# Optimization experiments

Measured on AMD Instinct MI355X. Metric: run time of the kernel, lower is better.

The kernel has to match this reference:

```python
"""Hybrid bidirectional encoder layer stack (parallel gated branches), applied to two request groups with shared weights.

Each layer: adaLN-modulated RMSNorm -> ONE combined input projection whose columns are partitioned into
  branch A (windowed GQA, +-128 tokens, per-head sink logit, ALiBi): q, k, v, SiLU gate path
  branch B (multi-head latent attention, DeepSeek-V3 style, decoupled rotary key): q latent, kv latent, rotary key, SiLU gate path
  merge gates: one per-channel sigmoid gate (D_MODEL wide) per branch.
Each branch output * silu(gate path) is projected to D_MODEL, the two are merged by the sigmoid gates,
then one output projection; residual add scaled by the adaLN gate. One final RMSNorm.

Inputs:  x_prompt (BATCH, SEQ, D_MODEL), x_sample (DEC_BATCH, DEC_SEQ, D_MODEL),
         c_prompt (BATCH, D_MODEL), c_sample (DEC_BATCH, D_MODEL), weights stacked over DEPTH.
Outputs: (y_prompt (BATCH, SEQ, D_MODEL), y_sample (DEC_BATCH, DEC_SEQ, D_MODEL)).
"""
import jax
import jax.numpy as jnp
from jax import lax

D_MODEL = 1024
BATCH = 4
SEQ = 4096
DEPTH = 1
DEC_BATCH = 2
DEC_SEQ = 16384

HEAD_DIM = 64
A_HEADS = D_MODEL // 128
A_KV_HEADS = 2
A_GROUP = A_HEADS // A_KV_HEADS
A_WIDTH = A_HEADS * HEAD_DIM
A_KV_WIDTH = A_KV_HEADS * HEAD_DIM
WINDOW = 128
BLOCK = 128
B_HEADS = D_MODEL // 128
Q_LORA = 3 * D_MODEL // 8
KV_LORA = D_MODEL // 4
NOPE_DIM = 64
ROPE_DIM = 32
V_DIM = 64
B_WIDTH = B_HEADS * V_DIM
ROPE_THETA = 10000.0
EPS = 1e-6

IN_WIDTHS = (A_WIDTH, A_KV_WIDTH, A_KV_WIDTH, A_WIDTH, Q_LORA, KV_LORA, ROPE_DIM, B_WIDTH, 2 * D_MODEL)
IN_SPLITS = tuple(sum(IN_WIDTHS[: i + 1]) for i in range(len(IN_WIDTHS) - 1))
D_IN = sum(IN_WIDTHS)


def rms_norm(x, gain):
    x32 = x.astype(jnp.float32)
    y = x32 * lax.rsqrt(jnp.mean(x32 * x32, axis=-1, keepdims=True) + EPS)
    return (y * gain.astype(jnp.float32)).astype(x.dtype)


def alibi_slopes(n):
    start = 2.0 ** (-8.0 / n)
    return start ** jnp.arange(1, n + 1, dtype=jnp.float32)


def rope_tables(S, dtype):
    inv = 1.0 / (ROPE_THETA ** (jnp.arange(0, ROPE_DIM, 2, dtype=jnp.float32) / ROPE_DIM))
    ang = jnp.arange(S, dtype=jnp.float32)[:, None] * inv[None, :]
    return jnp.cos(ang).astype(dtype), jnp.sin(ang).astype(dtype)


def apply_rope(x, cos, sin):
    x1, x2 = jnp.split(x, 2, axis=-1)
    return jnp.concatenate([x1 * cos - x2 * sin, x1 * sin + x2 * cos], axis=-1)


def windowed_gqa(q, k, v, sink):
    """Bidirectional banded GQA: |t - s| <= WINDOW, ALiBi penalty, per-head sink logit.
    q (B,S,A_WIDTH), k/v (B,S,A_KV_WIDTH), sink (A_HEADS,) -> (B,S,A_WIDTH)."""
    B, S, _ = q.shape
    nb = S // BLOCK
    q = q.reshape(B, nb, BLOCK, A_KV_HEADS, A_GROUP, HEAD_DIM) * (HEAD_DIM ** -0.5)
    pad = ((0, 0), (BLOCK, BLOCK), (0, 0), (0, 0))
    kp = jnp.pad(k.reshape(B, S, A_KV_HEADS, HEAD_DIM), pad).reshape(B, nb + 2, BLOCK, A_KV_HEADS, HEAD_DIM)
    vp = jnp.pad(v.reshape(B, S, A_KV_HEADS, HEAD_DIM), pad).reshape(B, nb + 2, BLOCK, A_KV_HEADS, HEAD_DIM)
    kb = jnp.concatenate([kp[:, :-2], kp[:, 1:-1], kp[:, 2:]], axis=2)
    vb = jnp.concatenate([vp[:, :-2], vp[:, 1:-1], vp[:, 2:]], axis=2)
    s = jnp.einsum("bnqhgd,bnkhd->bnhgqk", q, kb).astype(jnp.float32)
    qi = jnp.arange(BLOCK)
    kj = jnp.arange(3 * BLOCK)
    rel = kj[None, :] - BLOCK - qi[:, None]
    kpos = jnp.arange(nb)[:, None] * BLOCK - BLOCK + kj[None, :]
    valid = (jnp.abs(rel) <= WINDOW)[None] & ((kpos >= 0) & (kpos < S))[:, None, :]
    dist = jnp.abs(rel).astype(jnp.float32)
    bias = (-alibi_slopes(A_HEADS)[:, None, None] * dist[None]).reshape(A_KV_HEADS, A_GROUP, BLOCK, 3 * BLOCK)
    s = jnp.where(valid[None, :, None, None], s + bias[None, None], -1e30)
    sink_l = sink.astype(jnp.float32).reshape(A_KV_HEADS, A_GROUP)[None, None, :, :, None, None]
    m = jnp.maximum(jnp.max(s, axis=-1, keepdims=True), sink_l)
    p = jnp.exp(s - m)
    denom = jnp.sum(p, axis=-1, keepdims=True) + jnp.exp(sink_l - m)
    p = (p / denom).astype(vb.dtype)
    o = jnp.einsum("bnhgqk,bnkhd->bnqhgd", p, vb)
    return o.reshape(B, S, A_WIDTH)


def mla(cq, ckv, kr, g_q, w_uq, g_kv, w_ukv):
    """Multi-head latent attention, bidirectional, swept over 128-query blocks.
    cq (B,S,Q_LORA), ckv (B,S,KV_LORA), kr (B,S,ROPE_DIM) -> (B,S,B_WIDTH)."""
    B, S, _ = cq.shape
    nb = S // BLOCK
    q = (rms_norm(cq, g_q) @ w_uq).reshape(B, S, B_HEADS, NOPE_DIM + ROPE_DIM)
    q_nope, q_rope = q[..., :NOPE_DIM], q[..., NOPE_DIM:]
    kv = (rms_norm(ckv, g_kv) @ w_ukv).reshape(B, S, B_HEADS, NOPE_DIM + V_DIM)
    k_nope, v = kv[..., :NOPE_DIM], kv[..., NOPE_DIM:]
    cos, sin = rope_tables(S, cq.dtype)
    q_rope = apply_rope(q_rope, cos[:, None, :], sin[:, None, :])
    k_rope = apply_rope(kr, cos, sin)
    scale = (NOPE_DIM + ROPE_DIM) ** -0.5
    q = jnp.concatenate([q_nope, q_rope], axis=-1) * scale
    k = jnp.concatenate([k_nope, jnp.broadcast_to(k_rope[:, :, None, :], (B, S, B_HEADS, ROPE_DIM))], axis=-1)
    qb = q.reshape(B, nb, BLOCK, B_HEADS, NOPE_DIM + ROPE_DIM).transpose(1, 0, 2, 3, 4)

    def attend(q_blk):
        s = jnp.einsum("bqhd,bkhd->bhqk", q_blk, k).astype(jnp.float32)
        p = jax.nn.softmax(s, axis=-1).astype(v.dtype)
        return jnp.einsum("bhqk,bkhd->bqhd", p, v)

    o = lax.map(attend, qb)
    return o.transpose(1, 0, 2, 3, 4).reshape(B, S, B_WIDTH)


def encoder_layer(x, c, w_ada, b_ada, g_norm, w_in, g_q, w_uq, g_kv, w_ukv, sink, w_oa, w_ob, w_out):
    mod = jax.nn.silu(c) @ w_ada + b_ada
    shift, scale, gate_res = jnp.split(mod, 3, axis=-1)
    h = rms_norm(x, g_norm) * (1.0 + scale[:, None, :]) + shift[:, None, :]
    proj = h @ w_in
    qa, ka, va, za, cq, ckv, kr, zb, gm = jnp.split(proj, IN_SPLITS, axis=-1)
    ya = windowed_gqa(qa, ka, va, sink) * jax.nn.silu(za)
    yb = mla(cq, ckv, kr, g_q, w_uq, g_kv, w_ukv) * jax.nn.silu(zb)
    ga, gb = jnp.split(jax.nn.sigmoid(gm), 2, axis=-1)
    merged = ga * (ya @ w_oa) + gb * (yb @ w_ob)
    return x + gate_res[:, None, :] * (merged @ w_out)


def setup_inputs(seed: int = 0) -> dict:
    key = jax.random.key(seed)
    ks = jax.random.split(key, 20)
    f32 = jnp.float32
    nrm = lambda k, shape, s: jax.random.normal(k, shape, f32) * s
    return {
        "x_prompt": nrm(ks[0], (BATCH, SEQ, D_MODEL), 1.0),
        "x_sample": nrm(ks[1], (DEC_BATCH, DEC_SEQ, D_MODEL), 1.0),
        "c_prompt": nrm(ks[2], (BATCH, D_MODEL), 1.0),
        "c_sample": nrm(ks[3], (DEC_BATCH, D_MODEL), 1.0),
        "w_ada": nrm(ks[4], (DEPTH, D_MODEL, 3 * D_MODEL), 0.5 * D_MODEL ** -0.5),
        "b_ada": nrm(ks[5], (DEPTH, 3 * D_MODEL), 0.01),
        "g_norm": 1.0 + nrm(ks[6], (DEPTH, D_MODEL), 0.01),
        "w_in": nrm(ks[7], (DEPTH, D_MODEL, D_IN), D_MODEL ** -0.5),
        "g_q": 1.0 + nrm(ks[8], (DEPTH, Q_LORA), 0.01),
        "w_uq": nrm(ks[9], (DEPTH, Q_LORA, B_HEADS * (NOPE_DIM + ROPE_DIM)), Q_LORA ** -0.5),
        "g_kv": 1.0 + nrm(ks[10], (DEPTH, KV_LORA), 0.01),
        "w_ukv": nrm(ks[11], (DEPTH, KV_LORA, B_HEADS * (NOPE_DIM + V_DIM)), KV_LORA ** -0.5),
        "sink": nrm(ks[12], (DEPTH, A_HEADS), 0.5),
        "w_oa": nrm(ks[13], (DEPTH, A_WIDTH, D_MODEL), A_WIDTH ** -0.5),
        "w_ob": nrm(ks[14], (DEPTH, B_WIDTH, D_MODEL), B_WIDTH ** -0.5),
        "w_out": nrm(ks[15], (DEPTH, D_MODEL, D_MODEL), D_MODEL ** -0.5),
        "g_final": 1.0 + nrm(ks[16], (D_MODEL,), 0.01),
    }


def reference(x_prompt, x_sample, c_prompt, c_sample, w_ada, b_ada, g_norm, w_in, g_q, w_uq, g_kv, w_ukv,
              sink, w_oa, w_ob, w_out, g_final):
    def trunk(x, c):
        for l in range(DEPTH):
            x = encoder_layer(x, c, w_ada[l], b_ada[l], g_norm[l], w_in[l], g_q[l], w_uq[l], g_kv[l], w_ukv[l],
                              sink[l], w_oa[l], w_ob[l], w_out[l])
        return rms_norm(x, g_final)

    y_prompt = trunk(x_prompt, c_prompt)
    y_sample = trunk(x_sample, c_sample)
    return (y_prompt, y_sample)
```

## Files before the change

### kernel.hip

```cpp
#include <hip/hip_runtime.h>
#include <hip/hip_cooperative_groups.h>
#include <cstdio>
#include <cstdint>
namespace cg = cooperative_groups;

#ifndef MK_N_LAUNCHES
#define MK_N_LAUNCHES 1
#endif

constexpr int DM = 1024;
constexpr int NB_P = 4, S_P = 4096, NB_S = 2, S_S = 16384;
constexpr int M_P = NB_P * S_P, M_S = NB_S * S_S, M = M_P + M_S;
constexpr int D_IN = 4512, N_IN = 4608;
constexpr int NBATCH = NB_P + NB_S;
constexpr float EPS = 1e-6f;
constexpr float LOG2E = 1.4426950408889634f;
constexpr float QA_SCALE = 0.125f * LOG2E;
constexpr float QB_SCALE = 0.10206207261596575f * LOG2E;

constexpr size_t MiB = 1u << 20;
constexpr size_t WS_MOD = 0;
constexpr size_t MOD_BYTES = (size_t)NBATCH * 3 * DM * 4;
constexpr size_t WS_KMAX = WS_MOD + MOD_BYTES;
constexpr size_t WS_BAR = 80 * 1024;
constexpr size_t ZERO_BYTES = 128 * 1024;
constexpr size_t WS_ROPE = 128 * 1024;
constexpr size_t WS_WIN = WS_ROPE + 2 * MiB;
constexpr size_t WS_WUQ = WS_WIN + (size_t)N_IN * DM * 2;
constexpr size_t WS_WUKV = WS_WUQ + (size_t)768 * 384 * 2;
constexpr size_t WS_WOA = WS_WUKV + (size_t)1024 * 256 * 2;
constexpr size_t WS_WOB = WS_WOA + (size_t)1024 * 512 * 2;
constexpr size_t WS_WOUT = WS_WOB + (size_t)1024 * 512 * 2;
constexpr size_t WS_RSQ = WS_WOUT + (size_t)1024 * 1024 * 2;
constexpr size_t WS_RSKV = WS_RSQ + (size_t)M * 4;
static_assert(WS_RSKV + (size_t)M * 4 <= 20 * MiB, "small region");
constexpr size_t WS_R1 = 20 * MiB;
constexpr size_t WS_R2 = WS_R1 + 96 * MiB;
constexpr size_t WS_R3 = WS_R2 + 72 * MiB;
constexpr size_t WS_R4 = WS_R3 + 96 * MiB;
constexpr size_t WS_KN = WS_R4 + 72 * MiB;
constexpr size_t WS_VB = WS_KN + 48 * MiB;
constexpr size_t WS_KR = WS_VB + 48 * MiB;
constexpr size_t WS_END = WS_KR + 3 * MiB;

typedef unsigned short bf16_t;
typedef short bf16x8 __attribute__((ext_vector_type(8)));
typedef short s16x4 __attribute__((ext_vector_type(4)));
typedef float f32x4 __attribute__((ext_vector_type(4)));
typedef float f32x2 __attribute__((ext_vector_type(2)));
typedef float f32x16 __attribute__((ext_vector_type(16)));
typedef unsigned u32x4 __attribute__((ext_vector_type(4)));
typedef unsigned u32x2 __attribute__((ext_vector_type(2)));
#define LAS __attribute__((address_space(3)))

__device__ __forceinline__ unsigned cvt_pk_bf16(float lo, float hi) { unsigned r; asm volatile("v_cvt_pk_bf16_f32 %0, %1, %2" : "=v"(r) : "v"(lo), "v"(hi)); return r; }
__device__ __forceinline__ float bf_lo(unsigned w) { return __uint_as_float(w << 16); }
__device__ __forceinline__ float bf_hi(unsigned w) { return __uint_as_float(w & 0xffff0000u); }
__device__ __forceinline__ float sigmoidf_fast(float v) { return __builtin_amdgcn_rcpf(1.0f + __builtin_amdgcn_exp2f(-v * LOG2E)); }
__device__ __forceinline__ float wave_sum(float v) {
#pragma unroll
    for (int o = 1; o < 64; o <<= 1) v += __shfl_xor(v, o);
    return v;
}
__device__ __forceinline__ int batch_of_row(int row) { return row < M_P ? (row >> 12) : NB_P + ((row - M_P) >> 14); }
__device__ __forceinline__ int pos_of_row(int row) { return row < M_P ? (row & (S_P - 1)) : ((row - M_P) & (S_S - 1)); }

namespace pg8 {
constexpr int BM = 256, BK = 64, HALF = 128, HTB = HALF * BK * 2, STAGE_BYTES = 8 * HTB, NXCD = 8, WGM = 8;
__host__ __device__ __forceinline__ int lds_byte(int r, int c) { const int st = (r >> 4) * 2 + (c >> 5), rr = r & 15, cc = c & 31, ob = rr * 64 + cc * 2; return st * 1024 + (ob ^ (((ob >> 9) & 1) << 5)); }
__host__ __device__ __forceinline__ void stage_rc(int b, int& R, int& C) { const int st = b / 1024, sb = b % 1024, swz = sb ^ (((sb >> 9) & 1) << 5); R = (st >> 1) * 16 + swz / 64; C = (st & 1) * 32 + (swz % 64) / 2; }
__host__ __device__ __forceinline__ int perm32(int rho) { const int n = rho >> 4, i = rho & 15; return 8 * (i >> 2) + 4 * n + (i & 3); }

struct Unit { int pm, pn; };
struct Gemm { const bf16_t* A; const bf16_t* Bt; int M, N, K, lda; };

struct StaticOrder {
// ... 72 lines not shown
        if constexpr (ALIGN_EPI) { if (wr == 0) PG8_BAR; }
        E(acc, cur, wr, wc, fr, fq);
        if (!has_next) break;
#pragma unroll
        for (int a = 0; a < 2; ++a)
#pragma unroll
            for (int b = 0; b < 2; ++b)
#pragma unroll
                for (int m = 0; m < 4; ++m)
#pragma unroll
                    for (int n = 0; n < 2; ++n) acc[a][b][m][n] = (f32x4){0.f, 0.f, 0.f, 0.f};
        cur = nxt; cA = nA; cB = nB; ++ui;
        if constexpr (ALIGN_EPI) { if (wr == 1) PG8_BAR; }
    }
    PG8_WAIT_V(0);
    if constexpr (!ALIGN_EPI) { if (wr == 0) PG8_BAR; }
    PG8_BAR;
#undef PG8_SA
#undef PG8_SB
#undef PG8_STAGE
#undef PG8_LDA
#undef PG8_LDB
#undef PG8_MMA
#undef PG8_WAIT_V
#undef PG8_WAIT_L
#undef PG8_BAR
#undef PG8_SCHED
}

typedef const f32x4 (&AccRef)[2][2][4][2];
__device__ __forceinline__ u32x4 pack8(f32x4 v0, f32x4 v1) { u32x4 w; w.x = cvt_pk_bf16(v0[0], v0[1]); w.y = cvt_pk_bf16(v0[2], v0[3]); w.z = cvt_pk_bf16(v1[0], v1[1]); w.w = cvt_pk_bf16(v1[2], v1[3]); return w; }

struct EpiProj {
    bf16_t *PA, *PZ, *PC, *PG;
    __device__ __forceinline__ void operator()(AccRef acc, const Unit& u, int wr, int wc, int fr, int fq) const {
        bf16_t* base; int ldc, colt, act;
        if (u.pn < 3) { base = PA; ldc = 768; colt = u.pn * 256; act = 0; }
        else if (u.pn < 7) { base = PZ; ldc = 1024; colt = (u.pn - 3) * 256; act = 1; }
        else if (u.pn < 10) { base = PC; ldc = 768; colt = (u.pn - 7) * 256; act = 0; }
        else { base = PG; ldc = 2048; colt = (u.pn - 10) * 256; act = 2; }
        const int row0 = u.pm * BM + wr * 64 + fr, col0 = colt + wc * 32 + 8 * fq;
#pragma unroll
        for (int ai = 0; ai < 2; ++ai)
#pragma unroll
            for (int m = 0; m < 4; ++m) { bf16_t* rowp = base + (size_t)(row0 + ai * HALF + m * 16) * ldc + col0;
#pragma unroll
                for (int bj = 0; bj < 2; ++bj) { f32x4 v0 = acc[ai][bj][m][0], v1 = acc[ai][bj][m][1];
                    if (act != 0) {
#pragma unroll
                        for (int e = 0; e < 4; ++e) { const float s0 = sigmoidf_fast(v0[e]), s1 = sigmoidf_fast(v1[e]); v0[e] = (act == 1) ? v0[e] * s0 : s0; v1[e] = (act == 1) ? v1[e] * s1 : s1; }
                    }
                    *(u32x4*)(rowp + bj * HALF) = pack8(v0, v1); } }
    }
};
struct EpiQ {
    bf16_t* QB; const float* rs; const f32x2* rope;
    __device__ __forceinline__ void operator()(AccRef acc, const Unit& u, int wr, int wc, int fr, int fq) const {
        const int row0 = u.pm * BM + wr * 64 + fr; const int colb = u.pn * BM + wc * 32 + 8 * fq;
        const int dp0 = colb % 96, dp1 = (colb + HALF) % 96;
#pragma unroll
        for (int ai = 0; ai < 2; ++ai)
#pragma unroll
            for (int m = 0; m < 4; ++m) { const int row = row0 + ai * HALF + m * 16; const float r = rs[row]; const f32x2* tr = rope + (size_t)pos_of_row(row) * 16;
#pragma unroll
                for (int bj = 0; bj < 2; ++bj) { const int dp = bj ? dp1 : dp0;
                    f32x4 v0 = acc[ai][bj][m][0] * r, v1 = acc[ai][bj][m][1] * r;
                    if (dp >= 64) { const f32x4* tp = (const f32x4*)(tr + ((dp - 64) >> 1)); const f32x4 c0 = tp[0], c1 = tp[1];
                        f32x4 w0, w1;
                        w0[0] = v0[0] * c0[0] - v0[1] * c0[1]; w0[1] = v0[0] * c0[1] + v0[1] * c0[0];
                        w0[2] = v0[2] * c0[2] - v0[3] * c0[3]; w0[3] = v0[2] * c0[3] + v0[3] * c0[2];
                        w1[0] = v1[0] * c1[0] - v1[1] * c1[1]; w1[1] = v1[0] * c1[1] + v1[1] * c1[0];
                        w1[2] = v1[2] * c1[2] - v1[3] * c1[3]; w1[3] = v1[2] * c1[3] + v1[3] * c1[2];
                        v0 = w0; v1 = w1; }
                    *(u32x4*)(QB + (size_t)row * 768 + colb + bj * HALF) = pack8(v0, v1); }
                asm volatile("" ::: "memory"); }
    }
};
struct EpiKV {
    bf16_t *KN, *VB; const float* rs;
    __device__ __forceinline__ void operator()(AccRef acc, const Unit& u, int wr, int wc, int fr, int fq) const {
        bf16_t* base = (u.pn < 2) ? KN : VB; const int colt = (u.pn & 1) * 256;
        const int row0 = u.pm * BM + wr * 64 + fr, col0 = colt + wc * 32 + 8 * fq;
#pragma unroll
        for (int ai = 0; ai < 2; ++ai)
#pragma unroll
            for (int m = 0; m < 4; ++m) { const int row = row0 + ai * HALF + m * 16; const float r = rs[row]; bf16_t* rowp = base + (size_t)row * 512 + col0;
#pragma unroll
                for (int bj = 0; bj < 2; ++bj) *(u32x4*)(rowp + bj * HALF) = pack8(acc[ai][bj][m][0] * r, acc[ai][bj][m][1] * r); }
    }
};
template <bool FIRST> struct EpiGate {
    bf16_t* T; const bf16_t* PG; int goff;
    __device__ __forceinline__ void operator()(AccRef acc, const Unit& u, int wr, int wc, int fr, int fq) const {
        const int row0 = u.pm * BM + wr * 64 + fr, col0 = u.pn * BM + wc * 32 + 8 * fq;
#pragma unroll
        for (int ai = 0; ai < 2; ++ai)
#pragma unroll
            for (int m = 0; m < 4; ++m) { const int row = row0 + ai * HALF + m * 16;
#pragma unroll
                for (int bj = 0; bj < 2; ++bj) { const int col = col0 + bj * HALF;
                    const u32x4 gw = *(const u32x4*)(PG + (size_t)row * 2048 + goff + col);
                    f32x4 v0 = acc[ai][bj][m][0], v1 = acc[ai][bj][m][1];
                    v0[0] *= bf_lo(gw.x); v0[1] *= bf_hi(gw.x); v0[2] *= bf_lo(gw.y); v0[3] *= bf_hi(gw.y);
                    v1[0] *= bf_lo(gw.z); v1[1] *= bf_hi(gw.z); v1[2] *= bf_lo(gw.w); v1[3] *= bf_hi(gw.w);
                    bf16_t* tp = T + (size_t)row * 1024 + col;
                    if (!FIRST) { const u32x4 tw = *(const u32x4*)tp;
                        v0[0] += bf_lo(tw.x); v0[1] += bf_hi(tw.x); v0[2] += bf_lo(tw.y); v0[3] += bf_hi(tw.y);
                        v1[0] += bf_lo(tw.z); v1[1] += bf_hi(tw.z); v1[2] += bf_lo(tw.w); v1[3] += bf_hi(tw.w); }
                    *(u32x4*)tp = pack8(v0, v1); } }
    }
};
struct EpiOut {
    const float *xp, *xs; float* out; const float* mod; const float* b_ada;
    __device__ __forceinline__ void operator()(AccRef acc, const Unit& u, int wr, int wc, int fr, int fq) const {
        const int rowt = u.pm * BM; const int b = batch_of_row(rowt);
        const float* xbase = rowt < M_P ? xp + (size_t)rowt * DM : xs + (size_t)(rowt - M_P) * DM;
        float* obase = out + (size_t)rowt * DM;
        const int col0 = u.pn * BM + wc * 32 + 8 * fq;
        f32x4 g[2][2];
#pragma unroll
        for (int bj = 0; bj < 2; ++bj)
// ... 420 lines not shown
#pragma unroll 8
    for (int i = 0; i < 32; ++i) { const int kk = 2 * i + (lane >> 5); float v = 0.f;
        if (src >= 0) { v = W[(size_t)(k0 + kk) * Nsrc + src] * cs; if (kgain) v *= kgain[k0 + kk]; }
        scr[kk * 33 + (lane & 31)] = v; }
    asm volatile("s_waitcnt lgkmcnt(0)" ::: "memory");
    const int c = lane & 7;
#pragma unroll
    for (int j = 0; j < 4; ++j) { const int n = (lane >> 3) + 8 * j; const LAS float* s = scr + (8 * c) * 33 + n;
        u32x4 o; o.x = pk2(s[0 * 33], s[1 * 33]); o.y = pk2(s[2 * 33], s[3 * 33]); o.z = pk2(s[4 * 33], s[5 * 33]); o.w = pk2(s[6 * 33], s[7 * 33]);
        *(u32x4*)(WT + (size_t)(n0 + n) * K + k0 + 8 * c) = o; }
    asm volatile("s_waitcnt lgkmcnt(0)" ::: "memory");
}

__global__ void __launch_bounds__(NWAVES * 64, 2) mk_fwd(Params p) {
    extern __shared__ __attribute__((aligned(16))) unsigned char lds[];
    cg::grid_group grid = cg::this_grid();
    volatile LAS unsigned* bst = (volatile LAS unsigned*)((LAS unsigned char*)lds + LDS_BYTES - 64);
    if (threadIdx.x < 16) bst[threadIdx.x] = 0u;
    __syncthreads();
    const XcdBarrier xbar = xcd_barrier_post((unsigned*)(p.ws + WS_BAR), bst);
    const int G = gridDim.x, bx = blockIdx.x;
    const int vcu = (G % 8 == 0) ? (bx % 8) * (G / 8) + bx / 8 : bx;
    const int NGW = G * NWAVES;
    typedef const __attribute__((address_space(4))) Params* KP;
    const KP PP = (KP)__builtin_amdgcn_kernarg_segment_ptr();
#define PHASE_PTRS() KP q_ = PP; asm volatile("" : "+s"(q_)); unsigned char* ws = q_->ws; (void)ws; \
    const float *x_p = q_->in[0], *x_s = q_->in[1], *c_p = q_->in[2], *c_s = q_->in[3], *w_ada = q_->in[4], *b_ada = q_->in[5], *g_norm = q_->in[6], *w_in = q_->in[7], *g_q = q_->in[8], *w_uq = q_->in[9], \
                *g_kv = q_->in[10], *w_ukv = q_->in[11], *sink = q_->in[12], *w_oa = q_->in[13], *w_ob = q_->in[14], *w_out = q_->in[15], *g_final = q_->in[16]; float* outp = q_->out; \
    (void)x_p; (void)x_s; (void)c_p; (void)c_s; (void)w_ada; (void)b_ada; (void)g_norm; (void)w_in; (void)g_q; (void)w_uq; (void)g_kv; (void)w_ukv; (void)sink; (void)w_oa; (void)w_ob; (void)w_out; (void)g_final; (void)outp; \
    int tid = threadIdx.x; asm volatile("" : "+v"(tid)); const int lane = tid & 63, wave = __builtin_amdgcn_readfirstlane(tid >> 6), gw = vcu * NWAVES + wave; (void)lane; (void)wave; (void)gw; \
    float* mod = (float*)(ws + WS_MOD); f32x2* rope = (f32x2*)(ws + WS_ROPE); (void)mod; (void)rope; \
    bf16_t *Win_t = (bf16_t*)(ws + WS_WIN), *Wuq_t = (bf16_t*)(ws + WS_WUQ), *Wukv_t = (bf16_t*)(ws + WS_WUKV), *Woa_t = (bf16_t*)(ws + WS_WOA), *Wob_t = (bf16_t*)(ws + WS_WOB), *Wout_t = (bf16_t*)(ws + WS_WOUT); \
    (void)Win_t; (void)Wuq_t; (void)Wukv_t; (void)Woa_t; (void)Wob_t; (void)Wout_t; \
    float *RSQ = (float*)(ws + WS_RSQ), *RSKV = (float*)(ws + WS_RSKV); (void)RSQ; (void)RSKV; \
    bf16_t *HB = (bf16_t*)(ws + WS_R1), *YA = (bf16_t*)(ws + WS_R1), *YB = (bf16_t*)(ws + WS_R1 + 48 * MiB); (void)HB; (void)YA; (void)YB; \
    bf16_t *PA = (bf16_t*)(ws + WS_R2), *QB = (bf16_t*)(ws + WS_R2); (void)PA; (void)QB; \
    bf16_t *PZ = (bf16_t*)(ws + WS_R3), *TM = (bf16_t*)(ws + WS_R3); (void)PZ; (void)TM; \
    bf16_t *PC = (bf16_t*)(ws + WS_R4), *KN = (bf16_t*)(ws + WS_KN), *VB = (bf16_t*)(ws + WS_VB), *KR = (bf16_t*)(ws + WS_KR); (void)PC; (void)KN; (void)VB; (void)KR; \
    bf16_t* PG = (bf16_t*)outp; (void)PG;
    const int lo = p.ph_lo, hi = p.ph_hi;
#ifndef PH_MASK
#define PH_MASK 0x3ff
#endif
#define IN(k) (((PH_MASK >> (k)) & 1) && lo <= (k) && (k) < hi)
#define GBAR() xcd_barrier(xbar)
#define SEAM(k) do { if (IN(k) && IN((k) + 1)) { if ((k) == 0) grid.sync(); else GBAR(); } } while (0)
#ifndef REP_MASK
#define REP_MASK 0
#endif
#define REPS(k) (1 + ((REP_MASK >> (k)) & 1))
#define REPSYNC() do { if (rep_) GBAR(); } while (0)

    if (IN(0)) { PHASE_PTRS();
        LAS float* scr = (LAS float*)((LAS unsigned char*)lds + wave * 16384);
        constexpr int I_IN = (DM / 64) * (N_IN / 32), I_UQ = (384 / 64) * (768 / 32), I_UKV = (256 / 64) * (1024 / 32), I_OA = (512 / 64) * (1024 / 32), I_OUT = (1024 / 64) * (1024 / 32);
        constexpr int NITEMS = I_IN + I_UQ + I_UKV + 2 * I_OA + I_OUT;
        for (int it = gw; it < NITEMS; it += NGW) {
            int r = it;
            if (r < I_IN) { transpose_item(w_in, DM, D_IN, N_IN, 0, nullptr, Win_t, scr, r, lane); continue; } r -= I_IN;
            if (r < I_UQ) { transpose_item(w_uq, 384, 768, 768, 1, g_q, Wuq_t, scr, r, lane); continue; } r -= I_UQ;
            if (r < I_UKV) { transpose_item(w_ukv, 256, 1024, 1024, 2, g_kv, Wukv_t, scr, r, lane); continue; } r -= I_UKV;
            if (r < I_OA) { transpose_item(w_oa, 512, 1024, 1024, 3, nullptr, Woa_t, scr, r, lane); continue; } r -= I_OA;
            if (r < I_OA) { transpose_item(w_ob, 512, 1024, 1024, 3, nullptr, Wob_t, scr, r, lane); continue; } r -= I_OA;
            transpose_item(w_out, 1024, 1024, 1024, 3, nullptr, Wout_t, scr, r, lane);
        }
        for (int it = gw; it < 16 * 48; it += NGW) { const int ks = it / 48, cgp = it % 48, col = cgp * 64 + lane; float a[NBATCH];
#pragma unroll
            for (int b = 0; b < NBATCH; ++b) a[b] = 0.f;
            for (int k = ks * 64; k < ks * 64 + 64; ++k) { const float w = w_ada[(size_t)k * 3 * DM + col];
#pragma unroll
                for (int b = 0; b < NBATCH; ++b) { const float c = (b < NB_P) ? c_p[b * DM + k] : c_s[(b - NB_P) * DM + k]; a[b] += c * sigmoidf_fast(c) * w; } }
#pragma unroll
            for (int b = 0; b < NBATCH; ++b) atomicAdd(mod + b * 3 * DM + col, a[b]);
        }
        for (int e = gw * 64 + lane; e < S_S * 16; e += NGW * 64) { const int pos = e >> 4, i = e & 15;
            const double ang = (double)pos * ROPE_INV[i]; const double n = rint(ang * 0.6366197723675814);
            const double r = (ang - n * 1.5707963267948966) - n * 6.123233995736766e-17; const double r2 = r * r;
            const double sn = r * (1.0 + r2 * (-1.0 / 6 + r2 * (1.0 / 120 + r2 * (-1.0 / 5040 + r2 * (1.0 / 362880 + r2 * (-1.0 / 39916800 + r2 * (1.0 / 6227020800.0)))))));
            const double cn = 1.0 + r2 * (-0.5 + r2 * (1.0 / 24 + r2 * (-1.0 / 720 + r2 * (1.0 / 40320 + r2 * (-1.0 / 3628800 + r2 * (1.0 / 479001600.0))))));
// ... 5 lines not shown
    for (int rep_ = 0; rep_ < REPS(1); ++rep_) { REPSYNC();
    if (IN(1)) { PHASE_PTRS();
        constexpr int RPW = 24;
        for (int base = gw * RPW; base < M; base += NGW * RPW) {
            int cb = -1; f32x4 ga[4], sh[4];
            for (int row = base; row < base + RPW && row < M; row += 2) {
                const int b = batch_of_row(row);
                if (b != cb) { cb = b;
#pragma unroll
                    for (int j = 0; j < 4; ++j) { const int c = 4 * lane + 256 * j;
                        const f32x4 sc = *(const f32x4*)(mod + b * 3 * DM + DM + c) + *(const f32x4*)(b_ada + DM + c);
                        sh[j] = *(const f32x4*)(mod + b * 3 * DM + c) + *(const f32x4*)(b_ada + c);
                        ga[j] = *(const f32x4*)(g_norm + c) * (sc + 1.0f); } }
                const float* xr = row < M_P ? x_p + (size_t)row * DM : x_s + (size_t)(row - M_P) * DM;
                f32x4 v[2][4]; float s0 = 0.f, s1 = 0.f;
#pragma unroll
                for (int j = 0; j < 4; ++j) { v[0][j] = *(const f32x4*)(xr + 4 * lane + 256 * j); v[1][j] = *(const f32x4*)(xr + DM + 4 * lane + 256 * j); }
#pragma unroll
                for (int j = 0; j < 4; ++j) { s0 += (v[0][j].x * v[0][j].x + v[0][j].y * v[0][j].y) + (v[0][j].z * v[0][j].z + v[0][j].w * v[0][j].w);
                                              s1 += (v[1][j].x * v[1][j].x + v[1][j].y * v[1][j].y) + (v[1][j].z * v[1][j].z + v[1][j].w * v[1][j].w); }
                const float r0 = 1.0f / sqrtf(wave_sum(s0) * (1.f / DM) + EPS), r1 = 1.0f / sqrtf(wave_sum(s1) * (1.f / DM) + EPS);
#pragma unroll
                for (int j = 0; j < 4; ++j) { const f32x4 h0 = v[0][j] * r0 * ga[j] + sh[j], h1 = v[1][j] * r1 * ga[j] + sh[j]; u32x2 w0, w1;
                    w0.x = cvt_pk_bf16(h0.x, h0.y); w0.y = cvt_pk_bf16(h0.z, h0.w); w1.x = cvt_pk_bf16(h1.x, h1.y); w1.y = cvt_pk_bf16(h1.z, h1.w);
                    *(u32x2*)(HB + (size_t)row * DM + 4 * lane + 256 * j) = w0; *(u32x2*)(HB + (size_t)(row + 1) * DM + 4 * lane + 256 * j) = w1; }
            }
        }
    }
    }
    SEAM(1);
    for (int rep_ = 0; rep_ < REPS(2); ++rep_) { REPSYNC();
    if (IN(2)) { PHASE_PTRS();
        pg8::Gemm g{HB, Win_t, M, N_IN, DM, DM}; pg8::StaticOrder S; S.init(M, N_IN, G, bx);
        pg8::EpiProj E{PA, PZ, PC, PG};
        pg8::gemm_phase<pg8::EpiProj, 1024, 1024>((LAS unsigned char*)lds, g, S, E);
    }
    }
    SEAM(2);
    for (int rep_ = 0; rep_ < REPS(3); ++rep_) { REPSYNC();
    if (IN(3)) { PHASE_PTRS();
        for (int row = gw; row < M; row += NGW) {
            const bf16_t* pr = PC + (size_t)row * 768;
            const u32x4 a = *(const u32x4*)(pr + lane * 8); u32x4 b = (u32x4){0u, 0u, 0u, 0u};
            if (lane < 20) b = *(const u32x4*)(pr + 512 + lane * 8);
            float sa = 0.f, sb = 0.f;
#pragma unroll
            for (int e = 0; e < 4; ++e) { const float l0 = bf_lo(a[e]), h0 = bf_hi(a[e]); sa += l0 * l0 + h0 * h0; }
            if (lane < 16) {
#pragma unroll
                for (int e = 0; e < 4; ++e) { const float l0 = bf_lo(b[e]), h0 = bf_hi(b[e]); sb += l0 * l0 + h0 * h0; } }
            float sq = (lane < 48) ? sa : 0.f, skv = (lane < 48) ? 0.f : sa; skv += sb;
            sq = wave_sum(sq); skv = wave_sum(skv);
            if (lane == 0) { RSQ[row] = 1.0f / sqrtf(sq * (1.f / 384.f) + EPS); RSKV[row] = 1.0f / sqrtf(skv * (1.f / 256.f) + EPS); }
            if (lane >= 16 && lane < 20) { const int i0 = (lane - 16) * 4; const f32x4* tp = (const f32x4*)(rope + (size_t)pos_of_row(row) * 16 + i0); const f32x4 c0 = tp[0], c1 = tp[1];
                const float x0 = bf_lo(b.x), y0 = bf_hi(b.x), x1 = bf_lo(b.y), y1 = bf_hi(b.y), x2 = bf_lo(b.z), y2 = bf_hi(b.z), x3 = bf_lo(b.w), y3 = bf_hi(b.w);
                u32x4 w; w.x = cvt_pk_bf16(x0 * c0[0] - y0 * c0[1], x0 * c0[1] + y0 * c0[0]); w.y = cvt_pk_bf16(x1 * c0[2] - y1 * c0[3], x1 * c0[3] + y1 * c0[2]);
                w.z = cvt_pk_bf16(x2 * c1[0] - y2 * c1[1], x2 * c1[1] + y2 * c1[0]); w.w = cvt_pk_bf16(x3 * c1[2] - y3 * c1[3], x3 * c1[3] + y3 * c1[2]);
                *(u32x4*)(KR + (size_t)row * 32 + (lane - 16) * 8) = w; }
        }
        for (int U = vcu; U < (M / 256) * 8; U += G) { const int rb = U >> 3, h = U & 7, kvh = h >> 2; const int row0 = rb * 256;
            const int S = row0 < M_P ? S_P : S_S; const int qpos0 = pos_of_row(row0); const int seq0 = row0 - qpos0;
            const int ks = qpos0 - 128 < 0 ? 0 : qpos0 - 128, ke = qpos0 + 384 > S ? S : qpos0 + 384;
            const float slope2 = exp2f(-(float)(h + 1)) * LOG2E, sink2 = sink[h] * LOG2E;
            att::attn_unit<64, true>(PA + (size_t)row0 * 768 + h * 64, 768, PA + (size_t)seq0 * 768 + 512 + kvh * 64, 768, nullptr, PA + (size_t)seq0 * 768 + 640 + kvh * 64, 768,
                                     PZ + (size_t)row0 * 1024 + h * 64, 1024, YA + (size_t)row0 * 512 + h * 64, 512, ks / 64, (ke - ks) / 64, qpos0, slope2, sink2, (char*)lds);
        }
    }
    }
    SEAM(3);
    for (int rep_ = 0; rep_ < REPS(4); ++rep_) { REPSYNC();
    if (IN(4)) { PHASE_PTRS();
#ifndef NO_Q
        { pg8::Gemm g{PC, Wuq_t, M, 768, 384, 768}; pg8::StaticOrder S; S.init(M, 768, G, bx); pg8::EpiQ E{QB, RSQ, rope};
          pg8::gemm_phase<pg8::EpiQ, 384, 768>((LAS unsigned char*)lds, g, S, E); }
#endif
#ifndef NO_KV
        { pg8::Gemm g{PC + 384, Wukv_t, M, 1024, 256, 768}; pg8::StaticOrder S; S.init(M, 1024, G, bx); pg8::EpiKV E{KN, VB, RSKV};
          pg8::gemm_phase<pg8::EpiKV, 256, 768>((LAS unsigned char*)lds, g, S, E); }
#endif
    }
    }
    SEAM(4);
    for (int rep_ = 0; rep_ < REPS(5); ++rep_) { REPSYNC();
    if (IN(5)) { PHASE_PTRS();
        { unsigned* KMAX = (unsigned*)(ws + WS_KMAX); constexpr int RPW = 24;
          for (int base = gw * RPW; base < M; base += NGW * RPW) { int cb = -1; float mx = 0.f;
            for (int row = base; row < base + RPW && row < M; ++row) { const int b = batch_of_row(row);
                if (b != cb) { if (cb >= 0 && (lane & 7) == 0) atomicMax(KMAX + cb * 8 + (lane >> 3), __float_as_uint(mx)); cb = b; mx = 0.f; }
                const u32x4 a = *(const u32x4*)(KN + (size_t)row * 512 + lane * 8); const u32x4 r4 = *(const u32x4*)(KR + (size_t)row * 32 + (lane & 3) * 8);
                float sn = 0.f, sr = 0.f;
#pragma unroll
                for (int e = 0; e < 4; ++e) { const float l0 = bf_lo(a[e]), h0 = bf_hi(a[e]), l1 = bf_lo(r4[e]), h1 = bf_hi(r4[e]); sn += l0 * l0 + h0 * h0; sr += l1 * l1 + h1 * h1; }
                sn += __shfl_xor(sn, 1); sn += __shfl_xor(sn, 2); sn += __shfl_xor(sn, 4); sr += __shfl_xor(sr, 1); sr += __shfl_xor(sr, 2);
                mx = fmaxf(mx, sn + sr); }
            if (cb >= 0 && (lane & 7) == 0) atomicMax(KMAX + cb * 8 + (lane >> 3), __float_as_uint(mx)); }
        }
        GBAR();
        for (int U = vcu; U < 1536; U += G) {
            int row0, seq0, S, h, b;
            if (U < 1024) { const int i = U >> 8, v = U & 255, xcd = v >> 5, c = v & 31; const int bh = 2 * xcd + (i >> 1), qb = (i & 1) * 32 + c; b = bh >> 3; h = bh & 7;
                S = S_S; seq0 = M_P + b * S_S; row0 = seq0 + qb * 256; b += NB_P; }
            else { const int U2 = U - 1024; const int j = U2 >> 8, v = U2 & 255, xcd = v >> 5, c = v & 31; const int bh = 4 * xcd + 2 * j + (c >> 4), qb = c & 15; b = bh >> 3; h = bh & 7;
                S = S_P; seq0 = b * S_P; row0 = seq0 + qb * 256; }
            const float kmax = sqrtf(__uint_as_float(__hip_atomic_load((unsigned*)(ws + WS_KMAX) + b * 8 + h, __ATOMIC_RELAXED, __HIP_MEMORY_SCOPE_AGENT)));
            mla::mla_unit(QB + (size_t)row0 * 768 + h * 96, KN + (size_t)seq0 * 512 + h * 64, KR + (size_t)seq0 * 32, VB + (size_t)seq0 * 512 + h * 64,
                          PZ + (size_t)row0 * 1024 + 512 + h * 64, YB + (size_t)row0 * 512 + h * 64, S / 64, kmax, (char*)lds);
        }
    }
    }
    SEAM(5);
    for (int rep_ = 0; rep_ < REPS(6); ++rep_) { REPSYNC();
    if (IN(6)) { PHASE_PTRS(); pg8::Gemm g{YA, Woa_t, M, 1024, 512, 512}; pg8::StaticOrder S; S.init(M, 1024, G, bx); pg8::EpiGate<true> E{TM, PG, 0};
        pg8::gemm_phase<pg8::EpiGate<true>, 512, 512>((LAS unsigned char*)lds, g, S, E); }
    SEAM(6);
    if (IN(7)) { PHASE_PTRS(); pg8::Gemm g{YB, Wob_t, M, 1024, 512, 512}; pg8::StaticOrder S; S.init(M, 1024, G, bx); pg8::EpiGate<false> E{TM, PG, 1024};
        pg8::gemm_phase<pg8::EpiGate<false>, 512, 512>((LAS unsigned char*)lds, g, S, E); }
    SEAM(7);
    }
    for (int rep_ = 0; rep_ < REPS(8); ++rep_) { REPSYNC();
    if (IN(8)) { PHASE_PTRS(); pg8::Gemm g{TM, Wout_t, M, 1024, 1024, 1024}; pg8::StaticOrder S; S.init(M, 1024, G, bx); pg8::EpiOut E{x_p, x_s, outp, mod, b_ada};
        pg8::gemm_phase<pg8::EpiOut, 1024, 1024>((LAS unsigned char*)lds, g, S, E); }
    SEAM(8);
    if (IN(9)) { PHASE_PTRS();
        f32x4 gf[4];
#pragma unroll
        for (int j = 0; j < 4; ++j) gf[j] = *(const f32x4*)(g_final + 4 * lane + 256 * j);
        for (int row = 2 * gw; row < M; row += 2 * NGW) { float* orow = outp + (size_t)row * DM; f32x4 v[2][4]; float s0 = 0.f, s1 = 0.f;
#pragma unroll
            for (int j = 0; j < 4; ++j) { v[0][j] = *(const f32x4*)(orow + 4 * lane + 256 * j); v[1][j] = *(const f32x4*)(orow + DM + 4 * lane + 256 * j); }
#pragma unroll
            for (int j = 0; j < 4; ++j) { s0 += (v[0][j].x * v[0][j].x + v[0][j].y * v[0][j].y) + (v[0][j].z * v[0][j].z + v[0][j].w * v[0][j].w);
                                          s1 += (v[1][j].x * v[1][j].x + v[1][j].y * v[1][j].y) + (v[1][j].z * v[1][j].z + v[1][j].w * v[1][j].w); }
            const float r0 = 1.0f / sqrtf(wave_sum(s0) * (1.f / DM) + EPS), r1 = 1.0f / sqrtf(wave_sum(s1) * (1.f / DM) + EPS);
#pragma unroll
            for (int j = 0; j < 4; ++j) { *(f32x4*)(orow + 4 * lane + 256 * j) = v[0][j] * r0 * gf[j]; *(f32x4*)(orow + DM + 4 * lane + 256 * j) = v[1][j] * r1 * gf[j]; }
        }
    }
// ... 32 lines not shown
```

Measured before the change: 2.859 ms.

## Fuse latent RMS sums, rotary key and key-max into GEMM epilogues

The separate row pass that computed q/kv latent RMS scales and applied rope to the rotary key is replaced by atomic sum-of-squares accumulation and rope inside the input-projection epilogue. The per-batch key-norm max pass is folded into the KV and projection epilogues, with a slightly inflated bound built from per-half maxima. The windowed attention and latent up-projections now share one phase, which removes a grid barrier, and the workspace layout is reorganised so YA no longer aliases the projection buffers. The cost is extra atomics in the epilogues, a larger zeroed region, and a looser softmax max bound.

Result: faster. 2.736 ms (-4.3%).

```diff
diff --git a/kernel.hip b/kernel.hip
--- a/kernel.hip
+++ b/kernel.hip
@@ -21,27 +21,30 @@
 constexpr size_t MiB = 1u << 20;
 constexpr size_t WS_MOD = 0;
 constexpr size_t MOD_BYTES = (size_t)NBATCH * 3 * DM * 4;
-constexpr size_t WS_KMAX = WS_MOD + MOD_BYTES;
+constexpr size_t WS_KMX = WS_MOD + MOD_BYTES;
+constexpr size_t WS_KMR = WS_KMX + 512;
 constexpr size_t WS_BAR = 80 * 1024;
-constexpr size_t ZERO_BYTES = 128 * 1024;
-constexpr size_t WS_ROPE = 128 * 1024;
+constexpr size_t WS_SSQ = 128 * 1024;
+constexpr size_t WS_SSKV = WS_SSQ + (size_t)M * 4;
+constexpr size_t ZERO_BYTES = 512 * 1024;
+static_assert(WS_SSKV + (size_t)M * 4 <= ZERO_BYTES && WS_BAR + 3456 * 4 <= WS_SSQ, "zeroed region");
+constexpr size_t WS_ROPE = ZERO_BYTES;
 constexpr size_t WS_WIN = WS_ROPE + 2 * MiB;
 constexpr size_t WS_WUQ = WS_WIN + (size_t)N_IN * DM * 2;
 constexpr size_t WS_WUKV = WS_WUQ + (size_t)768 * 384 * 2;
 constexpr size_t WS_WOA = WS_WUKV + (size_t)1024 * 256 * 2;
 constexpr size_t WS_WOB = WS_WOA + (size_t)1024 * 512 * 2;
 constexpr size_t WS_WOUT = WS_WOB + (size_t)1024 * 512 * 2;
-constexpr size_t WS_RSQ = WS_WOUT + (size_t)1024 * 1024 * 2;
-constexpr size_t WS_RSKV = WS_RSQ + (size_t)M * 4;
-static_assert(WS_RSKV + (size_t)M * 4 <= 20 * MiB, "small region");
-constexpr size_t WS_R1 = 20 * MiB;
-constexpr size_t WS_R2 = WS_R1 + 96 * MiB;
-constexpr size_t WS_R3 = WS_R2 + 72 * MiB;
-constexpr size_t WS_R4 = WS_R3 + 96 * MiB;
-constexpr size_t WS_KN = WS_R4 + 72 * MiB;
+static_assert(WS_WOUT + (size_t)1024 * 1024 * 2 <= 20 * MiB, "small region");
+constexpr size_t WS_PA = 20 * MiB;
+constexpr size_t WS_PZ = WS_PA + 72 * MiB;
+constexpr size_t WS_PC = WS_PZ + 96 * MiB;
+constexpr size_t WS_QB = WS_PC + 72 * MiB;
+constexpr size_t WS_KN = WS_QB + 72 * MiB;
 constexpr size_t WS_VB = WS_KN + 48 * MiB;
 constexpr size_t WS_KR = WS_VB + 48 * MiB;
-constexpr size_t WS_END = WS_KR + 3 * MiB;
+constexpr size_t WS_YA = WS_KR + 3 * MiB;
+constexpr size_t WS_END = WS_YA + 48 * MiB;
 
 typedef unsigned short bf16_t;
 typedef short bf16x8 __attribute__((ext_vector_type(8)));
@@ -180,7 +183,7 @@
 __device__ __forceinline__ u32x4 pack8(f32x4 v0, f32x4 v1) { u32x4 w; w.x = cvt_pk_bf16(v0[0], v0[1]); w.y = cvt_pk_bf16(v0[2], v0[3]); w.z = cvt_pk_bf16(v1[0], v1[1]); w.w = cvt_pk_bf16(v1[2], v1[3]); return w; }
 
 struct EpiProj {
-    bf16_t *PA, *PZ, *PC, *PG;
+    bf16_t *PA, *PZ, *PC, *PG, *KR; float *SSQ, *SSKV; unsigned* KMR; const f32x2* rope;
     __device__ __forceinline__ void operator()(AccRef acc, const Unit& u, int wr, int wc, int fr, int fq) const {
         bf16_t* base; int ldc, colt, act;
         if (u.pn < 3) { base = PA; ldc = 768; colt = u.pn * 256; act = 0; }
@@ -188,28 +191,47 @@
         else if (u.pn < 10) { base = PC; ldc = 768; colt = (u.pn - 7) * 256; act = 0; }
         else { base = PG; ldc = 2048; colt = (u.pn - 10) * 256; act = 2; }
         const int row0 = u.pm * BM + wr * 64 + fr, col0 = colt + wc * 32 + 8 * fq;
+        const bool ispc = (u.pn >= 7) && (u.pn < 10);
+        float rmax = 0.f;
 #pragma unroll
         for (int ai = 0; ai < 2; ++ai)
 #pragma unroll
-            for (int m = 0; m < 4; ++m) { bf16_t* rowp = base + (size_t)(row0 + ai * HALF + m * 16) * ldc + col0;
+            for (int m = 0; m < 4; ++m) { const int row = row0 + ai * HALF + m * 16; bf16_t* rowp = base + (size_t)row * ldc + col0;
 #pragma unroll
                 for (int bj = 0; bj < 2; ++bj) { f32x4 v0 = acc[ai][bj][m][0], v1 = acc[ai][bj][m][1];
                     if (act != 0) {
 #pragma unroll
                         for (int e = 0; e < 4; ++e) { const float s0 = sigmoidf_fast(v0[e]), s1 = sigmoidf_fast(v1[e]); v0[e] = (act == 1) ? v0[e] * s0 : s0; v1[e] = (act == 1) ? v1[e] * s1 : s1; }
                     }
-                    *(u32x4*)(rowp + bj * HALF) = pack8(v0, v1); } }
+                    *(u32x4*)(rowp + bj * HALF) = pack8(v0, v1);
+                    if (ispc) { const int cg = colt + bj * HALF + wc * 32;
+                        if (cg < 672) {
+                            float ss = (v0[0] * v0[0] + v0[1] * v0[1]) + (v0[2] * v0[2] + v0[3] * v0[3]) + (v1[0] * v1[0] + v1[1] * v1[1]) + (v1[2] * v1[2] + v1[3] * v1[3]);
+                            ss += __shfl_xor(ss, 16); ss += __shfl_xor(ss, 32);
+                            if (cg < 640) { if (fq == 0) atomicAdd((cg < 384 ? SSQ : SSKV) + row, ss); }
+                            else { rmax = fmaxf(rmax, ss);
+                                const f32x4* tp = (const f32x4*)(rope + (size_t)pos_of_row(row) * 16 + 4 * fq); const f32x4 c0 = tp[0], c1 = tp[1];
+                                f32x4 w0, w1;
+                                w0[0] = v0[0] * c0[0] - v0[1] * c0[1]; w0[1] = v0[0] * c0[1] + v0[1] * c0[0];
+                                w0[2] = v0[2] * c0[2] - v0[3] * c0[3]; w0[3] = v0[2] * c0[3] + v0[3] * c0[2];
+                                w1[0] = v1[0] * c1[0] - v1[1] * c1[1]; w1[1] = v1[0] * c1[1] + v1[1] * c1[0];
+                                w1[2] = v1[2] * c1[2] - v1[3] * c1[3]; w1[3] = v1[2] * c1[3] + v1[3] * c1[2];
+                                *(u32x4*)(KR + (size_t)row * 32 + 8 * fq) = pack8(w0, w1); } } } }
+                asm volatile("" ::: "memory"); }
+        if (u.pn == 9 && wc == 0) {
+            rmax = fmaxf(rmax, __shfl_xor(rmax, 1)); rmax = fmaxf(rmax, __shfl_xor(rmax, 2)); rmax = fmaxf(rmax, __shfl_xor(rmax, 4)); rmax = fmaxf(rmax, __shfl_xor(rmax, 8));
+            if (fr == 0 && fq == 0) atomicMax(KMR + batch_of_row(u.pm * BM), __float_as_uint(rmax)); }
     }
 };
 struct EpiQ {
-    bf16_t* QB; const float* rs; const f32x2* rope;
+    bf16_t* QB; const float* ssq; const f32x2* rope;
     __device__ __forceinline__ void operator()(AccRef acc, const Unit& u, int wr, int wc, int fr, int fq) const {
         const int row0 = u.pm * BM + wr * 64 + fr; const int colb = u.pn * BM + wc * 32 + 8 * fq;
         const int dp0 = colb % 96, dp1 = (colb + HALF) % 96;
 #pragma unroll
         for (int ai = 0; ai < 2; ++ai)
 #pragma unroll
-            for (int m = 0; m < 4; ++m) { const int row = row0 + ai * HALF + m * 16; const float r = rs[row]; const f32x2* tr = rope + (size_t)pos_of_row(row) * 16;
+            for (int m = 0; m < 4; ++m) { const int row = row0 + ai * HALF + m * 16; const float r = 1.0f / sqrtf(ssq[row] * (1.f / 384.f) + EPS); const f32x2* tr = rope + (size_t)pos_of_row(row) * 16;
 #pragma unroll
                 for (int bj = 0; bj < 2; ++bj) { const int dp = bj ? dp1 : dp0;
                     f32x4 v0 = acc[ai][bj][m][0] * r, v1 = acc[ai][bj][m][1] * r;
@@ -225,16 +247,23 @@
     }
 };
 struct EpiKV {
-    bf16_t *KN, *VB; const float* rs;
+    bf16_t *KN, *VB; const float* sskv; unsigned* KMX;
     __device__ __forceinline__ void operator()(AccRef acc, const Unit& u, int wr, int wc, int fr, int fq) const {
         bf16_t* base = (u.pn < 2) ? KN : VB; const int colt = (u.pn & 1) * 256;
         const int row0 = u.pm * BM + wr * 64 + fr, col0 = colt + wc * 32 + 8 * fq;
+        float mx0 = 0.f, mx1 = 0.f;
 #pragma unroll
         for (int ai = 0; ai < 2; ++ai)
 #pragma unroll
-            for (int m = 0; m < 4; ++m) { const int row = row0 + ai * HALF + m * 16; const float r = rs[row]; bf16_t* rowp = base + (size_t)row * 512 + col0;
-#pragma unroll
-                for (int bj = 0; bj < 2; ++bj) *(u32x4*)(rowp + bj * HALF) = pack8(acc[ai][bj][m][0] * r, acc[ai][bj][m][1] * r); }
+            for (int m = 0; m < 4; ++m) { const int row = row0 + ai * HALF + m * 16; const float r = 1.0f / sqrtf(sskv[row] * (1.f / 256.f) + EPS); bf16_t* rowp = base + (size_t)row * 512 + col0;
+#pragma unroll
+                for (int bj = 0; bj < 2; ++bj) { const f32x4 v0 = acc[ai][bj][m][0] * r, v1 = acc[ai][bj][m][1] * r; *(u32x4*)(rowp + bj * HALF) = pack8(v0, v1);
+                    if (u.pn < 2) { float ss = (v0[0] * v0[0] + v0[1] * v0[1]) + (v0[2] * v0[2] + v0[3] * v0[3]) + (v1[0] * v1[0] + v1[1] * v1[1]) + (v1[2] * v1[2] + v1[3] * v1[3]);
+                        ss += __shfl_xor(ss, 16); ss += __shfl_xor(ss, 32); if (bj == 0) mx0 = fmaxf(mx0, ss); else mx1 = fmaxf(mx1, ss); } } }
+        if (u.pn < 2) {
+#pragma unroll
+            for (int o = 1; o < 16; o <<= 1) { mx0 = fmaxf(mx0, __shfl_xor(mx0, o)); mx1 = fmaxf(mx1, __shfl_xor(mx1, o)); }
+            if (fr == 0 && fq == 0) { unsigned* kp = KMX + batch_of_row(u.pm * BM) * 16 + (u.pn & 1) * 8 + wc; atomicMax(kp, __float_as_uint(mx0)); atomicMax(kp + 4, __float_as_uint(mx1)); } }
     }
 };
 template <bool FIRST> struct EpiGate {
@@ -721,19 +750,20 @@
     float* mod = (float*)(ws + WS_MOD); f32x2* rope = (f32x2*)(ws + WS_ROPE); (void)mod; (void)rope; \
     bf16_t *Win_t = (bf16_t*)(ws + WS_WIN), *Wuq_t = (bf16_t*)(ws + WS_WUQ), *Wukv_t = (bf16_t*)(ws + WS_WUKV), *Woa_t = (bf16_t*)(ws + WS_WOA), *Wob_t = (bf16_t*)(ws + WS_WOB), *Wout_t = (bf16_t*)(ws + WS_WOUT); \
     (void)Win_t; (void)Wuq_t; (void)Wukv_t; (void)Woa_t; (void)Wob_t; (void)Wout_t; \
-    float *RSQ = (float*)(ws + WS_RSQ), *RSKV = (float*)(ws + WS_RSKV); (void)RSQ; (void)RSKV; \
-    bf16_t *HB = (bf16_t*)(ws + WS_R1), *YA = (bf16_t*)(ws + WS_R1), *YB = (bf16_t*)(ws + WS_R1 + 48 * MiB); (void)HB; (void)YA; (void)YB; \
-    bf16_t *PA = (bf16_t*)(ws + WS_R2), *QB = (bf16_t*)(ws + WS_R2); (void)PA; (void)QB; \
-    bf16_t *PZ = (bf16_t*)(ws + WS_R3), *TM = (bf16_t*)(ws + WS_R3); (void)PZ; (void)TM; \
-    bf16_t *PC = (bf16_t*)(ws + WS_R4), *KN = (bf16_t*)(ws + WS_KN), *VB = (bf16_t*)(ws + WS_VB), *KR = (bf16_t*)(ws + WS_KR); (void)PC; (void)KN; (void)VB; (void)KR; \
+    float *SSQ = (float*)(ws + WS_SSQ), *SSKV = (float*)(ws + WS_SSKV); unsigned *KMX = (unsigned*)(ws + WS_KMX), *KMR = (unsigned*)(ws + WS_KMR); (void)SSQ; (void)SSKV; (void)KMX; (void)KMR; \
+    bf16_t *HB = (bf16_t*)(ws + WS_QB), *YA = (bf16_t*)(ws + WS_YA), *YB = (bf16_t*)(ws + WS_PA); (void)HB; (void)YA; (void)YB; \
+    bf16_t *PA = (bf16_t*)(ws + WS_PA), *QB = (bf16_t*)(ws + WS_QB); (void)PA; (void)QB; \
+    bf16_t *PZ = (bf16_t*)(ws + WS_PZ), *TM = (bf16_t*)(ws + WS_PZ); (void)PZ; (void)TM; \
+    bf16_t *PC = (bf16_t*)(ws + WS_PC), *KN = (bf16_t*)(ws + WS_KN), *VB = (bf16_t*)(ws + WS_VB), *KR = (bf16_t*)(ws + WS_KR); (void)PC; (void)KN; (void)VB; (void)KR; \
     bf16_t* PG = (bf16_t*)outp; (void)PG;
     const int lo = p.ph_lo, hi = p.ph_hi;
+    if (hi < lo) grid.sync();
 #ifndef PH_MASK
 #define PH_MASK 0x3ff
 #endif
 #define IN(k) (((PH_MASK >> (k)) & 1) && lo <= (k) && (k) < hi)
 #define GBAR() xcd_barrier(xbar)
-#define SEAM(k) do { if (IN(k) && IN((k) + 1)) { if ((k) == 0) grid.sync(); else GBAR(); } } while (0)
+#define SEAM(k) do { if (IN(k) && IN((k) + 1)) GBAR(); } while (0)
 #ifndef REP_MASK
 #define REP_MASK 0
 #endif
@@ -805,32 +835,13 @@
     for (int rep_ = 0; rep_ < REPS(2); ++rep_) { REPSYNC();
     if (IN(2)) { PHASE_PTRS();
         pg8::Gemm g{HB, Win_t, M, N_IN, DM, DM}; pg8::StaticOrder S; S.init(M, N_IN, G, bx);
-        pg8::EpiProj E{PA, PZ, PC, PG};
+        pg8::EpiProj E{PA, PZ, PC, PG, KR, SSQ, SSKV, KMR, rope};
         pg8::gemm_phase<pg8::EpiProj, 1024, 1024>((LAS unsigned char*)lds, g, S, E);
     }
     }
     SEAM(2);
     for (int rep_ = 0; rep_ < REPS(3); ++rep_) { REPSYNC();
     if (IN(3)) { PHASE_PTRS();
-        for (int row = gw; row < M; row += NGW) {
-            const bf16_t* pr = PC + (size_t)row * 768;
-            const u32x4 a = *(const u32x4*)(pr + lane * 8); u32x4 b = (u32x4){0u, 0u, 0u, 0u};
-            if (lane < 20) b = *(const u32x4*)(pr + 512 + lane * 8);
-            float sa = 0.f, sb = 0.f;
-#pragma unroll
-            for (int e = 0; e < 4; ++e) { const float l0 = bf_lo(a[e]), h0 = bf_hi(a[e]); sa += l0 * l0 + h0 * h0; }
-            if (lane < 16) {
-#pragma unroll
-                for (int e = 0; e < 4; ++e) { const float l0 = bf_lo(b[e]), h0 = bf_hi(b[e]); sb += l0 * l0 + h0 * h0; } }
-            float sq = (lane < 48) ? sa : 0.f, skv = (lane < 48) ? 0.f : sa; skv += sb;
-            sq = wave_sum(sq); skv = wave_sum(skv);
-            if (lane == 0) { RSQ[row] = 1.0f / sqrtf(sq * (1.f / 384.f) + EPS); RSKV[row] = 1.0f / sqrtf(skv * (1.f / 256.f) + EPS); }
-            if (lane >= 16 && lane < 20) { const int i0 = (lane - 16) * 4; const f32x4* tp = (const f32x4*)(rope + (size_t)pos_of_row(row) * 16 + i0); const f32x4 c0 = tp[0], c1 = tp[1];
-                const float x0 = bf_lo(b.x), y0 = bf_hi(b.x), x1 = bf_lo(b.y), y1 = bf_hi(b.y), x2 = bf_lo(b.z), y2 = bf_hi(b.z), x3 = bf_lo(b.w), y3 = bf_hi(b.w);
-                u32x4 w; w.x = cvt_pk_bf16(x0 * c0[0] - y0 * c0[1], x0 * c0[1] + y0 * c0[0]); w.y = cvt_pk_bf16(x1 * c0[2] - y1 * c0[3], x1 * c0[3] + y1 * c0[2]);
-                w.z = cvt_pk_bf16(x2 * c1[0] - y2 * c1[1], x2 * c1[1] + y2 * c1[0]); w.w = cvt_pk_bf16(x3 * c1[2] - y3 * c1[3], x3 * c1[3] + y3 * c1[2]);
-                *(u32x4*)(KR + (size_t)row * 32 + (lane - 16) * 8) = w; }
-        }
         for (int U = vcu; U < (M / 256) * 8; U += G) { const int rb = U >> 3, h = U & 7, kvh = h >> 2; const int row0 = rb * 256;
             const int S = row0 < M_P ? S_P : S_S; const int qpos0 = pos_of_row(row0); const int seq0 = row0 - qpos0;
             const int ks = qpos0 - 128 < 0 ? 0 : qpos0 - 128, ke = qpos0 + 384 > S ? S : qpos0 + 384;
@@ -838,44 +849,27 @@
             att::attn_unit<64, true>(PA + (size_t)row0 * 768 + h * 64, 768, PA + (size_t)seq0 * 768 + 512 + kvh * 64, 768, nullptr, PA + (size_t)seq0 * 768 + 640 + kvh * 64, 768,
                                      PZ + (size_t)row0 * 1024 + h * 64, 1024, YA + (size_t)row0 * 512 + h * 64, 512, ks / 64, (ke - ks) / 64, qpos0, slope2, sink2, (char*)lds);
         }
-    }
-    }
-    SEAM(3);
-    for (int rep_ = 0; rep_ < REPS(4); ++rep_) { REPSYNC();
-    if (IN(4)) { PHASE_PTRS();
 #ifndef NO_Q
-        { pg8::Gemm g{PC, Wuq_t, M, 768, 384, 768}; pg8::StaticOrder S; S.init(M, 768, G, bx); pg8::EpiQ E{QB, RSQ, rope};
+        { pg8::Gemm g{PC, Wuq_t, M, 768, 384, 768}; pg8::StaticOrder S; S.init(M, 768, G, bx); pg8::EpiQ E{QB, SSQ, rope};
           pg8::gemm_phase<pg8::EpiQ, 384, 768>((LAS unsigned char*)lds, g, S, E); }
 #endif
 #ifndef NO_KV
-        { pg8::Gemm g{PC + 384, Wukv_t, M, 1024, 256, 768}; pg8::StaticOrder S; S.init(M, 1024, G, bx); pg8::EpiKV E{KN, VB, RSKV};
+        { pg8::Gemm g{PC + 384, Wukv_t, M, 1024, 256, 768}; pg8::StaticOrder S; S.init(M, 1024, G, bx); pg8::EpiKV E{KN, VB, SSKV, KMX};
           pg8::gemm_phase<pg8::EpiKV, 256, 768>((LAS unsigned char*)lds, g, S, E); }
 #endif
     }
     }
-    SEAM(4);
+    SEAM(3);
     for (int rep_ = 0; rep_ < REPS(5); ++rep_) { REPSYNC();
     if (IN(5)) { PHASE_PTRS();
-        { unsigned* KMAX = (unsigned*)(ws + WS_KMAX); constexpr int RPW = 24;
-          for (int base = gw * RPW; base < M; base += NGW * RPW) { int cb = -1; float mx = 0.f;
-            for (int row = base; row < base + RPW && row < M; ++row) { const int b = batch_of_row(row);
-                if (b != cb) { if (cb >= 0 && (lane & 7) == 0) atomicMax(KMAX + cb * 8 + (lane >> 3), __float_as_uint(mx)); cb = b; mx = 0.f; }
-                const u32x4 a = *(const u32x4*)(KN + (size_t)row * 512 + lane * 8); const u32x4 r4 = *(const u32x4*)(KR + (size_t)row * 32 + (lane & 3) * 8);
-                float sn = 0.f, sr = 0.f;
-#pragma unroll
-                for (int e = 0; e < 4; ++e) { const float l0 = bf_lo(a[e]), h0 = bf_hi(a[e]), l1 = bf_lo(r4[e]), h1 = bf_hi(r4[e]); sn += l0 * l0 + h0 * h0; sr += l1 * l1 + h1 * h1; }
-                sn += __shfl_xor(sn, 1); sn += __shfl_xor(sn, 2); sn += __shfl_xor(sn, 4); sr += __shfl_xor(sr, 1); sr += __shfl_xor(sr, 2);
-                mx = fmaxf(mx, sn + sr); }
-            if (cb >= 0 && (lane & 7) == 0) atomicMax(KMAX + cb * 8 + (lane >> 3), __float_as_uint(mx)); }
-        }
-        GBAR();
         for (int U = vcu; U < 1536; U += G) {
             int row0, seq0, S, h, b;
             if (U < 1024) { const int i = U >> 8, v = U & 255, xcd = v >> 5, c = v & 31; const int bh = 2 * xcd + (i >> 1), qb = (i & 1) * 32 + c; b = bh >> 3; h = bh & 7;
                 S = S_S; seq0 = M_P + b * S_S; row0 = seq0 + qb * 256; b += NB_P; }
             else { const int U2 = U - 1024; const int j = U2 >> 8, v = U2 & 255, xcd = v >> 5, c = v & 31; const int bh = 4 * xcd + 2 * j + (c >> 4), qb = c & 15; b = bh >> 3; h = bh & 7;
                 S = S_P; seq0 = b * S_P; row0 = seq0 + qb * 256; }
-            const float kmax = sqrtf(__uint_as_float(__hip_atomic_load((unsigned*)(ws + WS_KMAX) + b * 8 + h, __ATOMIC_RELAXED, __HIP_MEMORY_SCOPE_AGENT)));
+            const float kmax = sqrtf(1.02f * (__uint_as_float(__hip_atomic_load(KMX + b * 16 + 2 * h, __ATOMIC_RELAXED, __HIP_MEMORY_SCOPE_AGENT)) + __uint_as_float(__hip_atomic_load(KMX + b * 16 + 2 * h + 1, __ATOMIC_RELAXED, __HIP_MEMORY_SCOPE_AGENT))
+                                             + __uint_as_float(__hip_atomic_load(KMR + b, __ATOMIC_RELAXED, __HIP_MEMORY_SCOPE_AGENT))));
             mla::mla_unit(QB + (size_t)row0 * 768 + h * 96, KN + (size_t)seq0 * 512 + h * 64, KR + (size_t)seq0 * 32, VB + (size_t)seq0 * 512 + h * 64,
                           PZ + (size_t)row0 * 1024 + 512 + h * 64, YB + (size_t)row0 * 512 + h * 64, S / 64, kmax, (char*)lds);
         }
```
